# Kernel optimization log

Hardware: AMD Instinct MI355X
Metric: run time of the kernel (lower is better)

Reference implementation:

```python
import jax
import jax.numpy as jnp
from jax import lax
import numpy as np

D_MODEL = 1024
BATCH = 32
SEQ = 2048
DEPTH = 4

GRID_W = 64
N_MIXERS = 3
HEAD_DIM = 64
D_FF = 4 * D_MODEL
D_PLE = 256
NA_HEADS = D_MODEL // HEAD_DIM
NA_KH_MAX = 8
NA_KW = 16
GQA_HEADS = D_MODEL // HEAD_DIM
GQA_KV_HEADS = GQA_HEADS // 4
GQA_GROUP = GQA_HEADS // GQA_KV_HEADS
Q_BLOCK = 128
ROPE_THETA = 10000.0
ML_HEADS = 8
ML_DV = D_MODEL // ML_HEADS
ML_DQK = ML_DV // 2
ML_CHUNK = 64
N_A = (DEPTH + N_MIXERS - 1) // N_MIXERS
N_B = (DEPTH + N_MIXERS - 2) // N_MIXERS
N_C = DEPTH // N_MIXERS
DN_ALPHA = (2 * DEPTH) ** 0.25
DN_BETA = (8 * DEPTH) ** -0.25
EPS = 1e-6


def layer_norm(x, g, b):
    xf = x.astype(jnp.float32)
    mu = jnp.mean(xf, -1, keepdims=True)
    var = jnp.mean(jnp.square(xf - mu), -1, keepdims=True)
    return ((xf - mu) * lax.rsqrt(var + EPS) * g.astype(jnp.float32) + b.astype(jnp.float32)).astype(x.dtype)


def rms_norm(x, g):
    xf = x.astype(jnp.float32)
    return xf * lax.rsqrt(jnp.mean(jnp.square(xf), -1, keepdims=True) + EPS) * g.astype(jnp.float32)


def neighborhood_attention(x, w_qkv, rpb, w_o):
    bsz, seq, _ = x.shape
    rows = seq // GRID_W
    kh = min(NA_KH_MAX, rows)
    qkv = (x @ w_qkv).reshape(bsz, rows, GRID_W, 3, NA_HEADS, HEAD_DIM)
    q = qkv[:, :, :, 0] * HEAD_DIM ** -0.5
    k = qkv[:, :, :, 1]
    v = qkv[:, :, :, 2]
    col = np.arange(GRID_W)
    c0 = np.clip(col - NA_KW // 2, 0, GRID_W - NA_KW)
    col_in = (col[None, :] >= c0[:, None]) & (col[None, :] < c0[:, None] + NA_KW)
    dc = np.clip(col[None, :] - col[:, None], 1 - NA_KW, NA_KW - 1) + NA_KW - 1

    def row_block(r):
        r0 = jnp.clip(r - kh // 2, 0, rows - kh)
        q_r = lax.dynamic_index_in_dim(q, r, axis=1, keepdims=False)
        k_b = lax.dynamic_slice_in_dim(k, r0, kh, axis=1)
        v_b = lax.dynamic_slice_in_dim(v, r0, kh, axis=1)
        s = jnp.einsum('bqhd,bakhd->bhqak', q_r, k_b, preferred_element_type=jnp.float32)
        dr = r0 + jnp.arange(kh) - r + NA_KH_MAX - 1
        bias = rpb[:, dr[None, :, None], dc[:, None, :]].astype(jnp.float32)
        s = jnp.where(col_in[:, None, :], s + bias, -jnp.inf)
        pr = jax.nn.softmax(s, axis=(-2, -1))
        return jnp.einsum('bhqak,bakhd->bqhd', pr.astype(v.dtype), v_b)

    out = lax.map(row_block, jnp.arange(rows))
    return jnp.moveaxis(out, 0, 1).reshape(bsz, seq, D_MODEL) @ w_o


def axial_rope_tables(seq):
    t = jnp.arange(seq)
    row = (t // GRID_W).astype(jnp.float32)
    col = (t % GRID_W).astype(jnp.float32)
    n_pairs = HEAD_DIM // 4
    inv = ROPE_THETA ** (-jnp.arange(n_pairs, dtype=jnp.float32) / n_pairs)
    ang = jnp.concatenate([row[:, None] * inv, col[:, None] * inv], -1)
    return jnp.cos(ang), jnp.sin(ang)


def apply_rope(x, cos, sin):
    shape = (x.shape[1],) + (1,) * (x.ndim - 3) + (cos.shape[-1],)
    c = cos.reshape(shape)
    s = sin.reshape(shape)
    x0, x1 = x[..., 0::2], x[..., 1::2]
    return jnp.stack([x0 * c - x1 * s, x0 * s + x1 * c], -1).reshape(x.shape)


def gqa_axial(x, w_qkv, q_norm, k_norm, w_o):
    bsz, seq, _ = x.shape
    kvd = GQA_KV_HEADS * HEAD_DIM
    qkv = x @ w_qkv
    q = qkv[..., :D_MODEL].reshape(bsz, seq, GQA_KV_HEADS, GQA_GROUP, HEAD_DIM)
    k = qkv[..., D_MODEL:D_MODEL + kvd].reshape(bsz, seq, GQA_KV_HEADS, HEAD_DIM)
    v = qkv[..., D_MODEL + kvd:].reshape(bsz, seq, GQA_KV_HEADS, HEAD_DIM)
    cos, sin = axial_rope_tables(seq)
    q = (apply_rope(rms_norm(q, q_norm), cos, sin) * HEAD_DIM ** -0.5).astype(x.dtype)
    k = apply_rope(rms_norm(k, k_norm), cos, sin).astype(x.dtype)
    n_blk = seq // Q_BLOCK
    qb = jnp.moveaxis(q.reshape(bsz, n_blk, Q_BLOCK, GQA_KV_HEADS, GQA_GROUP, HEAD_DIM), 1, 0)

    def block(q_blk):
        s = jnp.einsum('bqkgd,bskd->bkgqs', q_blk, k, preferred_element_type=jnp.float32)
        pr = jax.nn.softmax(s, axis=-1)
        return jnp.einsum('bkgqs,bskd->bqkgd', pr.astype(v.dtype), v)

    out = lax.map(block, qb)
    return jnp.moveaxis(out, 0, 1).reshape(bsz, seq, D_MODEL) @ w_o


def mlstm_scan(q, k, v, log_i, log_f):
    bsz, nh, seq, dqk = q.shape
    dv = v.shape[-1]
    nc, L = seq // ML_CHUNK, ML_CHUNK
    qc, kc, vc = [jnp.moveaxis(a.reshape(bsz, nh, nc, L, a.shape[-1]), 2, 0) for a in (q, k, v)]
    ic, fc = [jnp.moveaxis(a.reshape(bsz, nh, nc, L), 2, 0) for a in (log_i, log_f)]
    tri = jnp.tril(jnp.ones((L, L), bool))

    def step(carry, xs):
        C, n, m = carry
        q_, k_, v_, li, lf = xs
        b = jnp.cumsum(lf, axis=-1)
        d = jnp.where(tri, b[..., :, None] - b[..., None, :] + li[..., None, :], -jnp.inf)
        inter = b + m[..., None]
        m_t = jnp.maximum(jnp.max(d, -1), inter)
        w = jnp.exp(d - m_t[..., None])
        s_inter = jnp.exp(inter - m_t)
        qk = jnp.einsum('bhtd,bhsd->bhts', q_, k_) * w
        num = s_inter[..., None] * jnp.einsum('bhtd,bhdv->bhtv', q_, C) + jnp.einsum('bhts,bhsv->bhtv', qk, v_)
        den = s_inter * jnp.einsum('bhtd,bhd->bht', q_, n) + jnp.sum(qk, -1)
        h = num / jnp.maximum(jnp.abs(den), jnp.exp(-m_t))[..., None]
        b_last = b[..., -1]
        g = b_last[..., None] - b + li
        m_new = jnp.maximum(b_last + m, jnp.max(g, -1))
        decay = jnp.exp(b_last + m - m_new)
        wk = jnp.exp(g - m_new[..., None])[..., None] * k_
        C_new = decay[..., None, None] * C + jnp.einsum('bhsd,bhsv->bhdv', wk, v_)
        n_new = decay[..., None] * n + jnp.sum(wk, -2)
        return (C_new, n_new, m_new), h

    init = (jnp.zeros((bsz, nh, dqk, dv), jnp.float32), jnp.zeros((bsz, nh, dqk), jnp.float32),
            jnp.zeros((bsz, nh), jnp.float32))
    _, h = lax.scan(step, init, (qc, kc, vc, ic, fc))
    return jnp.moveaxis(h, 0, 2).reshape(bsz, nh, seq, dv)


def mlstm_mixer(x, w_in, b_gates, norm_g, w_o):
    bsz, seq, _ = x.shape
    qk_w = ML_HEADS * ML_DQK
    z = x @ w_in

    def heads(a, dh):
        return a.reshape(bsz, seq, ML_HEADS, dh).transpose(0, 2, 1, 3).astype(jnp.float32)

    q = heads(z[..., :qk_w], ML_DQK) * ML_DQK ** -0.5
    k = heads(z[..., qk_w:2 * qk_w], ML_DQK)
    v = heads(z[..., 2 * qk_w:2 * qk_w + D_MODEL], ML_DV)
    o = jax.nn.sigmoid(z[..., 2 * qk_w + D_MODEL:2 * qk_w + 2 * D_MODEL].astype(jnp.float32))
    gates = (z[..., 2 * qk_w + 2 * D_MODEL:].astype(jnp.float32) + b_gates.astype(jnp.float32))
    gates = gates.reshape(bsz, seq, 4, ML_HEADS).transpose(2, 0, 3, 1)
    i_fw, f_fw, i_bw, f_bw = gates[0], gates[1], gates[2], gates[3]
    h_fw = mlstm_scan(q, k, v, i_fw, jax.nn.log_sigmoid(f_fw))
    flip = lambda a: jnp.flip(a, axis=2)
    h_bw = flip(mlstm_scan(flip(q), flip(k), flip(v), flip(i_bw), flip(jax.nn.log_sigmoid(f_bw))))
    h = (h_fw + h_bw).transpose(0, 2, 1, 3)
    h = rms_norm(h, norm_g.reshape(ML_HEADS, ML_DV)).reshape(bsz, seq, D_MODEL)
    return (o * h).astype(x.dtype) @ w_o


def setup_inputs(seed: int = 0) -> dict:
    key = jax.random.key(seed)
    ks = jax.random.split(key, 24)
    f32 = jnp.float32

    def dense(k, shape, scale=1.0):
        return jax.random.normal(k, shape, f32) * (shape[-2] ** -0.5) * scale

    def gain(k, shape):
        return 1.0 + 0.02 * jax.random.normal(k, shape, f32)

    def small(k, shape):
        return 0.02 * jax.random.normal(k, shape, f32)

    x = jax.random.normal(ks[0], (BATCH, SEQ, D_MODEL), f32)
    p = jax.random.normal(ks[1], (DEPTH, BATCH, SEQ, D_PLE), f32)
    na_scale = jnp.concatenate([jnp.ones((2 * D_MODEL,), f32), jnp.full((D_MODEL,), DN_BETA, f32)])
    na_w_qkv = dense(ks[2], (N_A, D_MODEL, 3 * D_MODEL)) * na_scale
    na_rpb = small(ks[3], (N_A, NA_HEADS, 2 * NA_KH_MAX - 1, 2 * NA_KW - 1))
    na_w_o = dense(ks[4], (N_A, D_MODEL, D_MODEL), DN_BETA)
    kvd = GQA_KV_HEADS * HEAD_DIM
    gq_scale = jnp.concatenate([jnp.ones((D_MODEL + kvd,), f32), jnp.full((kvd,), DN_BETA, f32)])
    gq_w_qkv = dense(ks[5], (N_B, D_MODEL, D_MODEL + 2 * kvd)) * gq_scale
    gq_q_norm = gain(ks[6], (N_B, HEAD_DIM))
    gq_k_norm = gain(ks[7], (N_B, HEAD_DIM))
    gq_w_o = dense(ks[8], (N_B, D_MODEL, D_MODEL), DN_BETA)
    ml_cols = 2 * ML_HEADS * ML_DQK + 2 * D_MODEL + 4 * ML_HEADS
    ml_w_in = dense(ks[9], (N_C, D_MODEL, ml_cols))
    f_bias = jnp.linspace(3.0, 6.0, ML_HEADS, dtype=f32)
    zero_b = jnp.zeros((ML_HEADS,), f32)
    ml_b_gates = (0.1 * jax.random.normal(ks[10], (N_C, 4, ML_HEADS), f32)
                  + jnp.stack([zero_b, f_bias, zero_b, f_bias])).reshape(N_C, 4 * ML_HEADS)
    ml_norm_g = gain(ks[11], (N_C, D_MODEL))
    ml_w_o = dense(ks[12], (N_C, D_MODEL, D_MODEL), DN_BETA)
    ln1_g = gain(ks[13], (DEPTH, D_MODEL))
    ln1_b = small(ks[14], (DEPTH, D_MODEL))
    w_ff1 = dense(ks[15], (DEPTH, D_MODEL, D_FF))
    w_ff2 = dense(ks[16], (DEPTH, D_FF, D_MODEL), DN_BETA)
    ln2_g = gain(ks[17], (DEPTH, D_MODEL))
    ln2_b = small(ks[18], (DEPTH, D_MODEL))
    w_ple_gate = dense(ks[19], (DEPTH, D_MODEL, D_MODEL))
    w_ple_proj = dense(ks[20], (DEPTH, D_PLE, D_MODEL), DN_BETA)
    return {'x': x, 'p': p, 'na_w_qkv': na_w_qkv, 'na_rpb': na_rpb, 'na_w_o': na_w_o,
            'gq_w_qkv': gq_w_qkv, 'gq_q_norm': gq_q_norm, 'gq_k_norm': gq_k_norm, 'gq_w_o': gq_w_o,
            'ml_w_in': ml_w_in, 'ml_b_gates': ml_b_gates, 'ml_norm_g': ml_norm_g, 'ml_w_o': ml_w_o,
            'ln1_g': ln1_g, 'ln1_b': ln1_b, 'w_ff1': w_ff1, 'w_ff2': w_ff2, 'ln2_g': ln2_g, 'ln2_b': ln2_b,
            'w_ple_gate': w_ple_gate, 'w_ple_proj': w_ple_proj}


def reference(x, p, na_w_qkv, na_rpb, na_w_o, gq_w_qkv, gq_q_norm, gq_k_norm, gq_w_o,
              ml_w_in, ml_b_gates, ml_norm_g, ml_w_o, ln1_g, ln1_b, w_ff1, w_ff2, ln2_g, ln2_b,
              w_ple_gate, w_ple_proj):
    for i in range(DEPTH):
        kind, j = i % N_MIXERS, i // N_MIXERS
        if kind == 0:
            mix = neighborhood_attention(x, na_w_qkv[j], na_rpb[j], na_w_o[j])
        elif kind == 1:
            mix = gqa_axial(x, gq_w_qkv[j], gq_q_norm[j], gq_k_norm[j], gq_w_o[j])
        else:
            mix = mlstm_mixer(x, ml_w_in[j], ml_b_gates[j], ml_norm_g[j], ml_w_o[j])
        x = layer_norm(DN_ALPHA * x + mix, ln1_g[i], ln1_b[i])
        hid = jnp.square(jax.nn.relu(x @ w_ff1[i]))
        ple = jax.nn.sigmoid(x @ w_ple_gate[i]) * (p[i] @ w_ple_proj[i])
        x = layer_norm(DN_ALPHA * x + hid @ w_ff2[i] + ple, ln2_g[i], ln2_b[i])
    return x
```

## Files before the change

### kernel.hip

```cpp
#include <hip/hip_runtime.h>
#include <hip/hip_cooperative_groups.h>
#include <cstdio>
#include <cstdint>
namespace cg = cooperative_groups;
namespace pg8 {
#define PG8_LAS __attribute__((address_space(3)))
typedef unsigned short bf16_t;
typedef short bf16x8 __attribute__((ext_vector_type(8)));
typedef float f32x4 __attribute__((ext_vector_type(4)));
typedef unsigned u32x4 __attribute__((ext_vector_type(4)));
constexpr int BM = 256, BK = 64, HALF = 128, HTB = HALF * BK * 2  , STAGE_BYTES = 8 * HTB, NXCD = 8, WGM = 8;

__host__ __device__ __forceinline__ int lds_byte(int r, int c) { const int st = (r >> 4) * 2 + (c >> 5), rr = r & 15, cc = c & 31, ob = rr * 64 + cc * 2; return st * 1024 + (ob ^ (((ob >> 9) & 1) << 5)); }
__host__ __device__ __forceinline__ void stage_rc(int b, int& R, int& C) { const int st = b / 1024, sb = b % 1024, swz = sb ^ (((sb >> 9) & 1) << 5); R = (st >> 1) * 16 + swz / 64; C = (st & 1) * 32 + (swz % 64) / 2; }
__host__ __device__ __forceinline__ int perm32(int rho) { const int n = rho >> 4, i = rho & 15; return 8 * (i >> 2) + 4 * n + (i & 3); }

struct Unit { int pm, pn; };
struct Gemm { const bf16_t* A; const bf16_t* Bt; int M, N, K; };

struct StaticOrder {
    int nM, nN, nwg, G, c;
    __host__ __device__ void init(int M, int N, int G_, int c_) { nM = M / BM; nN = N / BM; nwg = nM * nN; G = G_; c = c_; }
    __host__ __device__ bool next(int i, Unit& u) const {
        const long L = (long)i * G + c; if (L >= nwg) return false;
// ... 480 lines not shown
constexpr size_t WS_O = 698 * MiB;
constexpr size_t WS_PP = 826 * MiB;
constexpr size_t WS_H = 282 * MiB;
constexpr size_t WS_END = 954 * MiB;
constexpr int LDS_BYTES = 163840, LDS_CTL = LDS_BYTES - 512;

#define GAS __attribute__((address_space(1)))
#define LAS __attribute__((address_space(3)))
typedef unsigned short bf16;
typedef unsigned v4u __attribute__((ext_vector_type(4)));
typedef float f32x4 __attribute__((ext_vector_type(4)));
typedef short bf16x8 __attribute__((ext_vector_type(8)));
#define LDS_WAIT() asm volatile("s_waitcnt lgkmcnt(0)" ::: "memory")
typedef float f32x2_t_ __attribute__((ext_vector_type(2))); typedef __bf16 bf16x2_t_ __attribute__((ext_vector_type(2)));
__device__ __forceinline__ unsigned pk2(float lo, float hi) { const f32x2_t_ v = {lo, hi}; const bf16x2_t_ b = __builtin_convertvector(v, bf16x2_t_); return __builtin_bit_cast(unsigned, b); }
__device__ __forceinline__ unsigned f2bf(float f) { return pk2(f, f) & 0xffffu; }
__device__ __forceinline__ float bf2f(unsigned short h) { return __uint_as_float(((unsigned)h) << 16); }
__device__ __forceinline__ f32x4 mfma16(bf16x8 a, bf16x8 b, f32x4 c) { return __builtin_amdgcn_mfma_f32_16x16x32_bf16(a, b, c, 0, 0, 0); }
__device__ __forceinline__ float wave_sum(float v) {
#pragma unroll
    for (int o = 1; o < 64; o <<= 1) v += __shfl_xor(v, o);
    return v;
}

struct Args { const float* in[21]; float* out; unsigned char* ws; int skip, pad; };

__device__ __forceinline__ void p0_transpose_item(const float* W, int K, int N, bf16* WT, int row_off, LAS float* scr, int item, int lane) {
    const int nblk = N / 32, kb = item / nblk, nb = item % nblk, k0 = 64 * kb, n0 = 32 * nb;
#pragma unroll
    for (int i = 0; i < 32; ++i) { const int kk = 2 * i + (lane >> 5); scr[kk * 33 + (lane & 31)] = W[(size_t)(k0 + kk) * N + n0 + (lane & 31)]; }
    LDS_WAIT(); asm volatile("" ::: "memory");
    const int c = lane & 7;
#pragma unroll
    for (int j = 0; j < 4; ++j) { const int n = (lane >> 3) + 8 * j; const LAS float* s = scr + (8 * c) * 33 + n;
        v4u o; o.x = pk2(s[0 * 33], s[1 * 33]); o.y = pk2(s[2 * 33], s[3 * 33]); o.z = pk2(s[4 * 33], s[5 * 33]); o.w = pk2(s[6 * 33], s[7 * 33]);
        *(v4u*)(WT + (size_t)(row_off + n0 + n) * K + k0 + 8 * c) = o; }
    LDS_WAIT(); asm volatile("" ::: "memory");
}
struct WDesc { const float* src; int K, N; bf16* dst; int row_off; };
__device__ __forceinline__ WDesc wdesc(const Args& a, int idx) {
    const int l = idx / 6, kind = idx % 6; WDesc w; unsigned char* ws = a.ws;
    if (kind == 0) { w.K = 1024; w.row_off = 0; w.dst = (bf16*)(ws + WS_WIN + (size_t)l * 7 * MiB);
        if (l == 0) { w.src = a.in[2]; w.N = 3072; } else if (l == 1) { w.src = a.in[5]; w.N = 1536; } else if (l == 2) { w.src = a.in[9]; w.N = 3104; } else { w.src = a.in[2] + (size_t)1024 * 3072; w.N = 3072; } }
    else if (kind == 1) { w.K = 1024; w.N = 1024; w.row_off = 0; w.dst = (bf16*)(ws + WS_WO + (size_t)l * 2 * MiB);
        w.src = (l == 0) ? a.in[4] : (l == 1) ? a.in[8] : (l == 2) ? a.in[12] : a.in[4] + (size_t)1024 * 1024; }
    else if (kind == 2) { w.K = 1024; w.N = 4096; w.row_off = 0; w.dst = (bf16*)(ws + WS_W1G + (size_t)l * 10 * MiB); w.src = a.in[15] + (size_t)l * 1024 * 4096; }
    else if (kind == 3) { w.K = 1024; w.N = 1024; w.row_off = 4096; w.dst = (bf16*)(ws + WS_W1G + (size_t)l * 10 * MiB); w.src = a.in[19] + (size_t)l * 1024 * 1024; }
    else if (kind == 4) { w.K = 4096; w.N = 1024; w.row_off = 0; w.dst = (bf16*)(ws + WS_W2 + (size_t)l * 8 * MiB); w.src = a.in[16] + (size_t)l * 4096 * 1024; }
    else { w.K = 256; w.N = 1024; w.row_off = 0; w.dst = (bf16*)(ws + WS_WP + (size_t)l * (MiB / 2)); w.src = a.in[20] + (size_t)l * 256 * 1024; }
    return w;
}
__device__ __forceinline__ void cvt_rows(const float* src, bf16* dst, size_t n, int G) {
    const size_t nth = (size_t)G * 512, n8 = n / 8;
    for (size_t i = (size_t)blockIdx.x * 512 + threadIdx.x; i < n8; i += nth) {
        const f32x4 a = *(const f32x4*)(src + i * 8), b = *(const f32x4*)(src + i * 8 + 4);
        v4u o; o.x = pk2(a[0], a[1]); o.y = pk2(a[2], a[3]); o.z = pk2(b[0], b[1]); o.w = pk2(b[2], b[3]);
        *(v4u*)(dst + i * 8) = o; }
}
__device__ __forceinline__ void prologue_phase(const Args& a, LAS unsigned char* lds, int G) {
    const int tid = threadIdx.x, lane = tid & 63, wave = tid >> 6;
    LAS float* scr = (LAS float*)(lds + wave * 16384);
    const int gw = blockIdx.x * NWAVES + wave, NGW = G * NWAVES;
    for (int idx = 0; idx < 24; ++idx) { const WDesc w = wdesc(a, idx); const int nitems = (w.K / 64) * (w.N / 32);
        for (int it = gw; it < nitems; it += NGW) p0_transpose_item(w.src, w.K, w.N, w.dst, w.row_off, scr, it, lane); }
    {
        v4u* z = (v4u*)((bf16*)(a.ws + WS_WIN + (size_t)2 * 7 * MiB) + (size_t)3104 * 1024); const size_t n16 = (size_t)224 * 1024 * 2 / 16;
        for (size_t i = (size_t)blockIdx.x * 512 + tid; i < n16; i += (size_t)G * 512) z[i] = (v4u){0u, 0u, 0u, 0u}; }
    cvt_rows(a.in[0], (bf16*)(a.ws + WS_XN), (size_t)M * D, G);
    cvt_rows(a.in[1], (bf16*)(a.ws + WS_PB), (size_t)M * DPLE, G);
}
__device__ __forceinline__ void ln_phase_bf(bf16* X, const float* g, const float* bta, float* outf, int G) {
    const int lane = threadIdx.x & 63, wave = threadIdx.x >> 6; const int gw = blockIdx.x * NWAVES + wave, NGW = G * NWAVES;
    f32x4 gv[4], bv[4];
#pragma unroll
    for (int j = 0; j < 4; ++j) { const int c = (j >> 1) * 512 + 8 * lane + (j & 1) * 4; gv[j] = *(const f32x4*)(g + c); bv[j] = *(const f32x4*)(bta + c); }
    for (int m = gw; m < M; m += NGW) {
        bf16* xr = X + (size_t)m * D + 8 * lane;
        const v4u r0 = *(const v4u*)xr, r1 = *(const v4u*)(xr + 512);
        f32x4 v[4];
        v[0] = (f32x4){__uint_as_float(r0.x << 16), __uint_as_float(r0.x & 0xffff0000u), __uint_as_float(r0.y << 16), __uint_as_float(r0.y & 0xffff0000u)};
        v[1] = (f32x4){__uint_as_float(r0.z << 16), __uint_as_float(r0.z & 0xffff0000u), __uint_as_float(r0.w << 16), __uint_as_float(r0.w & 0xffff0000u)};
        v[2] = (f32x4){__uint_as_float(r1.x << 16), __uint_as_float(r1.x & 0xffff0000u), __uint_as_float(r1.y << 16), __uint_as_float(r1.y & 0xffff0000u)};
        v[3] = (f32x4){__uint_as_float(r1.z << 16), __uint_as_float(r1.z & 0xffff0000u), __uint_as_float(r1.w << 16), __uint_as_float(r1.w & 0xffff0000u)};
        float s = 0.f;
#pragma unroll
        for (int j = 0; j < 4; ++j) s += (v[j][0] + v[j][1]) + (v[j][2] + v[j][3]);
        const float mean = wave_sum(s) * (1.f / D); float s2 = 0.f;
#pragma unroll
        for (int j = 0; j < 4; ++j) { v[j] = v[j] - mean; s2 += (v[j][0] * v[j][0] + v[j][1] * v[j][1]) + (v[j][2] * v[j][2] + v[j][3] * v[j][3]); }
        const float rstd = 1.f / sqrtf(wave_sum(s2) * (1.f / D) + LN_EPS);
#pragma unroll
        for (int j = 0; j < 4; ++j) v[j] = v[j] * rstd * gv[j] + bv[j];
        if (outf) { float* o = outf + (size_t)m * D + 8 * lane; *(f32x4*)o = v[0]; *(f32x4*)(o + 4) = v[1]; *(f32x4*)(o + 512) = v[2]; *(f32x4*)(o + 516) = v[3]; }
        else { *(v4u*)xr = (v4u){pk2(v[0][0], v[0][1]), pk2(v[0][2], v[0][3]), pk2(v[1][0], v[1][1]), pk2(v[1][2], v[1][3])};
               *(v4u*)(xr + 512) = (v4u){pk2(v[2][0], v[2][1]), pk2(v[2][2], v[2][3]), pk2(v[3][0], v[3][1]), pk2(v[3][2], v[3][3])}; }
    }
}

__device__ __forceinline__ void ln_rows32(bf16* X, int row0, const float* g, const float* bta, float* outf) {
    const int lane = threadIdx.x & 63;
    f32x4 gv[4], bv[4];
#pragma unroll
    for (int j = 0; j < 4; ++j) { const int c = (j >> 1) * 512 + 8 * lane + (j & 1) * 4; gv[j] = *(const f32x4*)(g + c); bv[j] = *(const f32x4*)(bta + c); }
    for (int it = 0; it < 8; ++it) {
        v4u r0[4], r1[4];
#pragma unroll
        for (int q = 0; q < 4; ++q) { const bf16* xr = X + (size_t)(row0 + it * 4 + q) * D + 8 * lane; r0[q] = *(const v4u*)xr; r1[q] = *(const v4u*)(xr + 512); }
#pragma unroll
        for (int q = 0; q < 4; ++q) {
            f32x4 v[4];
// ... 100 lines not shown
                            const int dc = min(max(kc - c + 15, 0), 30); const float bias = rp[dr * 31 + dc] * 1.4426950408889634f; bt[ai][cb][j] = valid ? bias : -INFINITY; } } }
            f32x4 sc[4][2]; float mx = -INFINITY;
#pragma unroll
            for (int ai = 0; ai < 4; ++ai) { const int slot = (r0 + half * 4 + ai) & 7;
#pragma unroll
                for (int cb = 0; cb < 2; ++cb) { const int kidx = slot * 64 + kc0 + cb * 16 + l15; const LAS unsigned char* ka = Kimg + kidx * 128;
                    const bf16x8 k0 = *(const LAS bf16x8*)(ka + ((quad ^ (kidx & 7)) * 16)), k1 = *(const LAS bf16x8*)(ka + (((quad + 4) ^ (kidx & 7)) * 16));
                    f32x4 acc = {0.f, 0.f, 0.f, 0.f}; acc = mfma16(k0, qf0, acc); acc = mfma16(k1, qf1, acc);
                    acc = acc + bt[ai][cb];
                    mx = fmaxf(fmaxf(fmaxf(mx, acc[0]), fmaxf(acc[1], acc[2])), acc[3]); sc[ai][cb] = acc; } }
            mx = fmaxf(mx, __shfl_xor(mx, 16)); mx = fmaxf(mx, __shfl_xor(mx, 32));
            float sum = 0.f;
#pragma unroll
            for (int ai = 0; ai < 4; ++ai)
#pragma unroll
                for (int cb = 0; cb < 2; ++cb)
#pragma unroll
                    for (int j = 0; j < 4; ++j) { const float p = __builtin_amdgcn_exp2f(sc[ai][cb][j] - mx); sc[ai][cb][j] = p; sum += p; }
            sum += __shfl_xor(sum, 16); sum += __shfl_xor(sum, 32);
            f32x4 o[4];
#pragma unroll
            for (int db = 0; db < 4; ++db) o[db] = (f32x4){0.f, 0.f, 0.f, 0.f};
#pragma unroll
            for (int ai = 0; ai < 4; ++ai) { const int slot = (r0 + half * 4 + ai) & 7;
                const v4u pw = {pk2(sc[ai][0][0], sc[ai][0][1]), pk2(sc[ai][0][2], sc[ai][0][3]), pk2(sc[ai][1][0], sc[ai][1][1]), pk2(sc[ai][1][2], sc[ai][1][3])};
                const bf16x8 pb = __builtin_bit_cast(bf16x8, pw);
                const int ch = (kc0 >> 2) + quad;
#pragma unroll
                for (int db = 0; db < 4; ++db) { const LAS unsigned char* va = Vimg + (slot * 64 + db * 16 + l15) * 128;
                    const u64_t lo = *(const LAS u64_t*)(va + ((ch ^ l15) * 8)), hi = *(const LAS u64_t*)(va + (((ch + 4) ^ l15) * 8));
                    const v4u vw = {(unsigned)lo, (unsigned)(lo >> 32), (unsigned)hi, (unsigned)(hi >> 32)};
                    o[db] = mfma16(__builtin_bit_cast(bf16x8, vw), pb, o[db]); } }
            if (half == 1) { LAS float* s = scr + jq * 18 * 64 + lane; s[0] = mx; s[64] = sum;
#pragma unroll
                for (int db = 0; db < 4; ++db)
#pragma unroll
                    for (int j = 0; j < 4; ++j) s[(2 + db * 4 + j) * 64] = o[db][j]; }
            __syncthreads();
            if (half == 0) { const LAS float* s = scr + jq * 18 * 64 + lane; const float m1 = s[0], l1 = s[64];
                const float m = fmaxf(mx, m1), f0 = __builtin_amdgcn_exp2f(mx - m), f1 = __builtin_amdgcn_exp2f(m1 - m); const float inv = 1.0f / (sum * f0 + l1 * f1);
                const float g0 = f0 * inv, g1 = f1 * inv;
                bf16* op = O + (tokb + r * 64 + c) * 1024 + h * 64 + quad * 4;
#pragma unroll
                for (int db = 0; db < 4; ++db) { float v[4];
#pragma unroll
                    for (int j = 0; j < 4; ++j) v[j] = o[db][j] * g0 + s[(2 + db * 4 + j) * 64] * g1;
                    *(u64_t*)(op + db * 16) = (u64_t)pk2(v[0], v[1]) | ((u64_t)pk2(v[2], v[3]) << 32); } }
            if (slide) NA_STAGE_WRITE(nk, nv, r0 & 7);
            __syncthreads();
        }
#undef NA_STAGE_WRITE
    }
}
__device__ __forceinline__ void gq_normrope_phase(bf16* QKV, const float* qn, const float* kn, int G) {
    const size_t total = (size_t)M * 20 * 8, nth = (size_t)G * 512;
    for (size_t g = (size_t)blockIdx.x * 512 + threadIdx.x; g < total; g += nth) {
        const size_t item = g >> 3; const int l8 = (int)(g & 7); const size_t tok = item / 20; const int hv = (int)(item % 20);
        bf16* p = QKV + tok * 1536 + hv * 64 + l8 * 8;
        const v4u raw = *(const v4u*)p; const unsigned rw[4] = {raw.x, raw.y, raw.z, raw.w};
        float x[8]; float ss = 0.f;
#pragma unroll
        for (int e = 0; e < 4; ++e) { x[2 * e] = __uint_as_float(rw[e] << 16); x[2 * e + 1] = __uint_as_float(rw[e] & 0xffff0000u); ss += x[2 * e] * x[2 * e] + x[2 * e + 1] * x[2 * e + 1]; }
        ss += __shfl_xor(ss, 1); ss += __shfl_xor(ss, 2); ss += __shfl_xor(ss, 4);
        const float rinv = 1.0f / sqrtf(ss * (1.f / 64.f) + 1e-6f);
        const float* gvec = ((hv < 16) ? qn : kn) + l8 * 8;
        const int s = (int)(tok & 2047), row = s >> 6, col = s & 63;
        const float scale = (hv < 16) ? (0.125f * 1.4426950408889634f) : 1.0f;
        unsigned ow[4];
#pragma unroll
        for (int pr = 0; pr < 4; ++pr) { const int i = l8 * 4 + pr; const float pos = (float)((i < 16) ? row : col); const int fi = i & 15;
            const float inv = exp2f(-(float)fi * (13.287712379549449f / 16.f)); const float ang = pos * inv;
            float rev = ang * 0.15915494309189535f; rev -= rintf(rev);
            const float sn = __builtin_amdgcn_sinf(rev), cs = __builtin_amdgcn_cosf(rev);
            const float x0 = x[2 * pr] * rinv * gvec[2 * pr], x1 = x[2 * pr + 1] * rinv * gvec[2 * pr + 1];
            ow[pr] = pk2((x0 * cs - x1 * sn) * scale, (x0 * sn + x1 * cs) * scale); }
        *(v4u*)p = (v4u){ow[0], ow[1], ow[2], ow[3]};
    }
}
__device__ __forceinline__ f32x4 tile_mma64(const LAS bf16* A, int arow0, const LAS bf16* Bt, int brow0, f32x4 acc, int l15, int quad) {
    const LAS bf16* ap = A + (arow0 + l15) * 72 + quad * 8; const LAS bf16* bp = Bt + (brow0 + l15) * 72 + quad * 8;
    acc = mfma16(*(const LAS bf16x8*)ap, *(const LAS bf16x8*)bp, acc);
    acc = mfma16(*(const LAS bf16x8*)(ap + 32), *(const LAS bf16x8*)(bp + 32), acc);
    return acc;
}
__device__ __forceinline__ void ml_phase(const bf16* Z, const float* gates, const float* norm_g, bf16* HFW, bf16* O, LAS unsigned char* lds, int G) {
    const int tid = threadIdx.x, lane = tid & 63, wave = tid >> 6, l15 = lane & 15, quad = lane >> 4;
    LAS bf16* Qs = (LAS bf16*)(lds);
    LAS bf16* Ks = (LAS bf16*)(lds + 9216);
    LAS bf16* Vt = (LAS bf16*)(lds + 18432);
    LAS bf16* Kt = (LAS bf16*)(lds + 39168);
    LAS bf16* Ct = (LAS bf16*)(lds + 48384);
    LAS bf16* As = (LAS bf16*)(lds + 69120);
    LAS float* Hs = (LAS float*)(lds + 78336);
    LAS float* vec = (LAS float*)(lds + 112128);
    for (int unit = blockIdx.x; unit < 256; unit += G) {
        const int b = unit >> 3, h = unit & 7; const size_t tokb = (size_t)b * 2048;
        for (int dir = 0; dir < 2; ++dir) {
            for (int i = tid; i < 144 * 72; i += 512) Ct[i] = 0;
            for (int i = tid; i < 16 * 72; i += 512) Vt[128 * 72 + i] = (i < 72) ? (bf16)0x3F80 : (bf16)0;
            f32x4 cst[4], cst8 = {0.f, 0.f, 0.f, 0.f};
#pragma unroll
            for (int i = 0; i < 4; ++i) cst[i] = (f32x4){0.f, 0.f, 0.f, 0.f};
            float m_run = 0.f;
            const int t8 = tid >> 3, ch = tid & 7;
#define ML_TOK(cs_, t_) (tokb + (size_t)(dir == 0 ? (cs_) * 64 + (t_) : 2047 - ((cs_) * 64 + (t_))))
            v4u pq, pk; bf16x8 pv[2]; float pli = 0.f, pf = 0.f;
#define ML_FETCH(cs_) do { const bf16* zr_ = Z + ML_TOK(cs_, t8) * 3072; pq = *(const v4u*)(zr_ + h * 64 + ch * 8); pk = *(const v4u*)(zr_ + 512 + h * 64 + ch * 8); \
                pv[0] = *(const bf16x8*)(zr_ + 1024 + h * 128 + ch * 8); pv[1] = *(const bf16x8*)(zr_ + 1024 + h * 128 + (ch + 8) * 8); \
                if (wave == 0) { const size_t tk_ = ML_TOK(cs_, lane); pli = gates[tk_ * 32 + dir * 16 + h]; pf = gates[tk_ * 32 + dir * 16 + 8 + h]; } } while (0)
            ML_FETCH(0);
            __syncthreads();
            for (int cs = 0; cs < 32; ++cs) {
                const size_t tok8 = ML_TOK(cs, t8);
                {
                    *(LAS v4u*)(Qs + t8 * 72 + ch * 8) = pq;
                    *(LAS v4u*)(Ks + t8 * 72 + ch * 8) = pk;
#pragma unroll
                    for (int i = 0; i < 2; ++i) { const int c16 = ch + 8 * i;
#pragma unroll
                        for (int e = 0; e < 8; ++e) Vt[(c16 * 8 + e) * 72 + t8] = (bf16)pv[i][e]; }
                }
                const float li = pli, f = pf;
                if (cs + 1 < 32) ML_FETCH(cs + 1);
                v4u hf0 = {0u, 0u, 0u, 0u}, hf1 = {0u, 0u, 0u, 0u}, og0 = {0u, 0u, 0u, 0u}, og1 = {0u, 0u, 0u, 0u};
                if (dir == 1) { const bf16* hp = HFW + tok8 * 1024 + h * 128 + ch * 16; hf0 = *(const v4u*)hp; hf1 = *(const v4u*)(hp + 8);
                    const bf16* og = Z + tok8 * 3072 + 2048 + h * 128 + ch * 16; og0 = *(const v4u*)og; og1 = *(const v4u*)(og + 8); }
                if (wave == 0) {
                    const float lf = fminf(f, 0.f) - log1pf(__expf(-fabsf(f)));
                    float bs = lf;
#pragma unroll
                    for (int o = 1; o < 64; o <<= 1) { const float y = __shfl_up(bs, o); if (lane >= o) bs += y; }
                    const float u = li - bs; float pm = u;
#pragma unroll
                    for (int o = 1; o < 64; o <<= 1) { const float y = __shfl_up(pm, o); if (lane >= o) pm = fmaxf(pm, y); }
                    const float Mt = fmaxf(pm, m_run), sint = __expf(m_run - Mt), mt = bs + Mt;
                    vec[lane] = u; vec[64 + lane] = Mt; vec[128 + lane] = sint; vec[192 + lane] = __expf(-mt);
                    m_run = __shfl(mt, 63);
                }
                __syncthreads();
                {
                    const int tb = wave >> 1;
#pragma unroll
                    for (int i = 0; i < 2; ++i) { const int sb = 2 * (wave & 1) + i;
                        f32x4 acc = {0.f, 0.f, 0.f, 0.f}; if (sb <= tb) acc = tile_mma64(Qs, tb * 16, Ks, sb * 16, acc, l15, quad);
                        const int s = sb * 16 + l15; const float us = vec[s];
#pragma unroll
                        for (int j = 0; j < 4; ++j) { const int t = tb * 16 + 4 * quad + j; const float w = (s <= t) ? __expf(us - vec[64 + t]) : 0.f; As[t * 72 + s] = (bf16)f2bf(acc[j] * w); } }
                    const float w63 = __expf(vec[t8] - vec[64 + 63]);
                    const bf16x8 kk = *(const LAS bf16x8*)(Ks + t8 * 72 + ch * 8);
#pragma unroll
                    for (int e = 0; e < 8; ++e) Kt[(ch * 8 + e) * 72 + t8] = (bf16)f2bf(bf2f((bf16)kk[e]) * w63);
                }
                __syncthreads();
                {
#pragma unroll
                    for (int tb = 0; tb < 4; ++tb) { const f32x4 z4 = {0.f, 0.f, 0.f, 0.f};
                        const f32x4 ah = tile_mma64(As, tb * 16, Vt, wave * 16, z4, l15, quad), ag = tile_mma64(Qs, tb * 16, Ct, wave * 16, z4, l15, quad);
#pragma unroll
                        for (int j = 0; j < 4; ++j) { const int t = tb * 16 + 4 * quad + j; Hs[t * 132 + wave * 16 + l15] = vec[128 + t] * ag[j] + ah[j]; } }
                    if (wave < 4) { const int tb = wave; const f32x4 z4 = {0.f, 0.f, 0.f, 0.f};
                        const f32x4 ah = tile_mma64(As, tb * 16, Vt, 128, z4, l15, quad), ag = tile_mma64(Qs, tb * 16, Ct, 128, z4, l15, quad);
                        if (l15 == 0) {
#pragma unroll
                            for (int j = 0; j < 4; ++j) { const int t = tb * 16 + 4 * quad + j; vec[256 + t] = vec[128 + t] * ag[j] + ah[j]; } } }
                }
                __syncthreads();
                {
                    const float decay = vec[128 + 63];
#pragma unroll
                    for (int db = 0; db < 4; ++db) { cst[db] = tile_mma64(Vt, wave * 16, Kt, db * 16, cst[db] * decay, l15, quad);
#pragma unroll
                        for (int j = 0; j < 4; ++j) Ct[(wave * 16 + 4 * quad + j) * 72 + db * 16 + l15] = (bf16)f2bf(cst[db][j]); }
                    if (wave < 4) { cst8 = tile_mma64(Vt, 128, Kt, wave * 16, cst8 * decay, l15, quad);
#pragma unroll
                        for (int j = 0; j < 4; ++j) Ct[(128 + 4 * quad + j) * 72 + wave * 16 + l15] = (bf16)f2bf(cst8[j]); }
                    const float dn = fmaxf(fabsf(vec[256 + t8]), vec[192 + t8]); const float rd = 1.0f / dn;
                    float hv[16];
#pragma unroll
                    for (int e = 0; e < 16; ++e) hv[e] = Hs[t8 * 132 + ch * 16 + e] * rd;
                    const size_t ho = tok8 * 1024 + h * 128 + ch * 16;
                    if (dir == 0) {
                        v4u w0, w1; w0.x = pk2(hv[0], hv[1]); w0.y = pk2(hv[2], hv[3]); w0.z = pk2(hv[4], hv[5]); w0.w = pk2(hv[6], hv[7]);
                        w1.x = pk2(hv[8], hv[9]); w1.y = pk2(hv[10], hv[11]); w1.z = pk2(hv[12], hv[13]); w1.w = pk2(hv[14], hv[15]);
                        *(v4u*)(HFW + ho) = w0; *(v4u*)(HFW + ho + 8) = w1;
                    } else {
                        const unsigned fw[8] = {hf0.x, hf0.y, hf0.z, hf0.w, hf1.x, hf1.y, hf1.z, hf1.w};
                        float ss = 0.f;
#pragma unroll
                        for (int e = 0; e < 8; ++e) { hv[2 * e] += __uint_as_float(fw[e] << 16); hv[2 * e + 1] += __uint_as_float(fw[e] & 0xffff0000u); ss += hv[2 * e] * hv[2 * e] + hv[2 * e + 1] * hv[2 * e + 1]; }
                        ss += __shfl_xor(ss, 1); ss += __shfl_xor(ss, 2); ss += __shfl_xor(ss, 4);
                        const float rinv = 1.0f / sqrtf(ss * (1.f / 128.f) + 1e-6f);
                        const unsigned gw_[8] = {og0.x, og0.y, og0.z, og0.w, og1.x, og1.y, og1.z, og1.w};
                        const float* ng = norm_g + h * 128 + ch * 16;
                        unsigned ow[8];
#pragma unroll
                        for (int e = 0; e < 8; ++e) { const float o0 = 1.0f / (1.0f + __expf(-__uint_as_float(gw_[e] << 16))), o1 = 1.0f / (1.0f + __expf(-__uint_as_float(gw_[e] & 0xffff0000u)));
                            ow[e] = pk2(hv[2 * e] * rinv * ng[2 * e] * o0, hv[2 * e + 1] * rinv * ng[2 * e + 1] * o1); }
                        *(v4u*)(O + ho) = (v4u){ow[0], ow[1], ow[2], ow[3]}; *(v4u*)(O + ho + 8) = (v4u){ow[4], ow[5], ow[6], ow[7]};
                    }
                }
                __syncthreads();
            }
#undef ML_FETCH
#undef ML_TOK
        }
    }
}
#define RLX_AGENT __ATOMIC_RELAXED, __HIP_MEMORY_SCOPE_AGENT
#define XB_TMO      128
#define XB_XCNT(j)  (256  + 64 * (j))
#define XB_XSUB(j)  (1280 + 64 * (j))
#define XB_XGEN(j)  (2304 + 64 * (j))
#define XB_TOP      3328
#define XB_TOPGEN   3392
#define XCD_BAR_WORDS 3456
#define XB_SPIN_CAP (1u << 18)

__device__ __forceinline__ unsigned xb_ld(unsigned* p)              { return __hip_atomic_load(p, __ATOMIC_RELAXED, __HIP_MEMORY_SCOPE_AGENT); }
__device__ __forceinline__ unsigned xb_add(unsigned* p, unsigned v) { return __hip_atomic_fetch_add(p, v, __ATOMIC_RELAXED, __HIP_MEMORY_SCOPE_AGENT); }
__device__ __forceinline__ unsigned xb_xcc_id() { return (unsigned)__builtin_amdgcn_s_getreg((3 << 11) | 20) & 0xFu; }
#define XB_SPIN(cond, bar) do { unsigned _sp = 0; while (cond) { __builtin_amdgcn_s_sleep(1); \
    if ((++_sp & 255u) == 0u) { if (xb_ld(&(bar)[XB_TMO])) break; if (_sp > XB_SPIN_CAP) { atomicAdd(&(bar)[XB_TMO], 1u); break; } } } } while (0)

struct XcdBarrier {
    unsigned* bar; unsigned x;
    volatile LAS unsigned* st;
// ... 36 lines not shown
            if (og + 1u == (tg + 1u) * nx) xb_add(&bar[XB_TOPGEN], 1u);
            else XB_SPIN(xb_ld(&bar[XB_TOPGEN]) == tg, bar);
            __builtin_amdgcn_fence(__ATOMIC_ACQUIRE, "agent");
            xb_add(&bar[XB_XGEN(b.x)], 1u);
            asm volatile("s_waitcnt vmcnt(0)" ::: "memory");
        } else {
            XB_SPIN(xb_ld(&bar[XB_XGEN(b.x)]) == gen, bar);
            __builtin_amdgcn_fence(__ATOMIC_ACQUIRE, "agent");
            asm volatile("s_waitcnt vmcnt(0)" ::: "memory");
        }
    }
    __syncthreads();
}

#define GSYNC() xcd_barrier(bar)
#define SKIP(bit) ((skipmask >> (bit)) & 1)
template <int L> __device__ __forceinline__ void layer_program(const Args& a, LAS unsigned char* lds, unsigned char* lds_raw, const int G, const XcdBarrier& bar, const int skipmask) {
    constexpr int kind = L % 3;
    unsigned char* ws = a.ws;
    bf16* XN = (bf16*)(ws + WS_XN); bf16* QKV = (bf16*)(ws + WS_QKV); bf16* OB = (bf16*)(ws + WS_O); bf16* PP = (bf16*)(ws + WS_PP); bf16* HB = (bf16*)(ws + WS_H);
    if (!SKIP(1)) { const bf16* Win = (const bf16*)(ws + WS_WIN + (size_t)L * 7 * MiB);
        if constexpr (kind == 2) { pg8::Gemm g{XN, Win, M, 3328, D}; pg8::StaticOrder S; S.init(M, 3328, G, (int)blockIdx.x);
            pg8::EpiMl E{QKV, (float*)(ws + WS_GATES), a.in[10]};
            pg8::gemm_phase<pg8::EpiMl, pg8::StaticOrder, true, true>(lds, g, S, E); }
        else { constexpr int N = (kind == 0) ? 3072 : 1536; pg8::Gemm g{XN, Win, M, N, D}; pg8::StaticOrder S; S.init(M, N, G, (int)blockIdx.x);
            pg8::EpiPlain E{QKV, N, (kind == 0) ? 1024 : 0, 0.125f * 1.4426950408889634f};
            pg8::gemm_phase<pg8::EpiPlain, pg8::StaticOrder, true, true>(lds, g, S, E); } }
    if (!SKIP(2)) { pg8::Gemm g{(const bf16*)(ws + WS_PB), (const bf16*)(ws + WS_WP + (size_t)L * (MiB / 2)), M, D, DPLE}; pg8::StaticOrder S; S.init(M, D, G, (int)blockIdx.x);
        pg8::EpiPlain E{PP, D, 0, 1.f};
        pg8::gemm_phase<pg8::EpiPlain, pg8::StaticOrder, true, true>(lds, g, S, E); }
    GSYNC();
    if constexpr (kind == 1) { if (!SKIP(3)) gq_normrope_phase(QKV, a.in[6], a.in[7], G); GSYNC(); }
    if (!SKIP(4)) {
        if constexpr (kind == 0) na_phase(QKV, a.in[3] + (size_t)(L / 3) * 16 * 15 * 31, OB, lds, G);
        else if constexpr (kind == 1) { const attn_body::AttnTensors AT{(const attn_body::bf16*)QKV, (const attn_body::bf16*)(QKV + 1024), (const attn_body::bf16*)(QKV + 1280), (attn_body::bf16*)OB};
            const attn_body::StaticOrder S(G, (int)blockIdx.x); attn_body::attn_phase<attn_body::StaticOrder>((char*)lds_raw, AT, S); }
        else ml_phase(QKV, (const float*)(ws + WS_GATES), a.in[11], (bf16*)a.out, OB, lds, G);
    }
    GSYNC();
    if (!SKIP(5)) { pg8::Gemm g{OB, (const bf16*)(ws + WS_WO + (size_t)L * 2 * MiB), M, D, D};
        PanelLnOrder S; S.nM = M / 256; S.G = G; S.c = (int)blockIdx.x; S.X = XN; S.g = a.in[13] + (size_t)L * D; S.bta = a.in[14] + (size_t)L * D; S.outf = nullptr;
        pg8::EpiResidBf E{XN, nullptr, DN_ALPHA};
        pg8::gemm_phase<pg8::EpiResidBf, PanelLnOrder, true, true>(lds, g, S, E); }
    GSYNC();
    if (!SKIP(7)) { if constexpr (L + 1 < DEPTH) cvt_rows(a.in[1] + (size_t)(L + 1) * M * DPLE, (bf16*)(ws + WS_PB), (size_t)M * DPLE, G);
        pg8::Gemm g{XN, (const bf16*)(ws + WS_W1G + (size_t)L * 10 * MiB), M, FF + D, D}; pg8::StaticOrder S; S.init(M, FF + D, G, (int)blockIdx.x);
        pg8::EpiFf1 E{HB, PP};
        pg8::gemm_phase<pg8::EpiFf1, pg8::StaticOrder, true, true>(lds, g, S, E); }
    GSYNC();
    if (!SKIP(8)) { pg8::Gemm g{HB, (const bf16*)(ws + WS_W2 + (size_t)L * 8 * MiB), M, D, FF}; pg8::StaticOrder S; S.init(M, D, G, (int)blockIdx.x);
        pg8::EpiResidBf E{XN, PP, DN_ALPHA};
        pg8::gemm_phase<pg8::EpiResidBf, pg8::StaticOrder, true, true>(lds, g, S, E); }
    GSYNC();
    if (!SKIP(9)) ln_phase_bf(XN, a.in[17] + (size_t)L * D, a.in[18] + (size_t)L * D, (L + 1 < DEPTH) ? nullptr : a.out, G);
    if constexpr (L + 1 < DEPTH) GSYNC();
}
__global__ void __launch_bounds__(NWAVES * 64, 2) fwd_megakernel(Args a) {
    extern __shared__ __attribute__((aligned(16))) unsigned char lds_raw[];
    LAS unsigned char* lds = (LAS unsigned char*)lds_raw;
    cg::grid_group grid = cg::this_grid();
    const int G = gridDim.x;
    { volatile LAS unsigned* z = (volatile LAS unsigned*)(lds + LDS_CTL); if (threadIdx.x < 64) z[threadIdx.x] = 0u; }
    __syncthreads();
    const XcdBarrier bar = xcd_barrier_post((unsigned*)a.ws + 4096, (volatile LAS unsigned*)(lds + LDS_CTL + 64));
#ifdef PROBE_SKIP
#ifndef PROBE_LAYERS
#define PROBE_LAYERS 15
#endif
    {
        const int skipmask = a.skip;
        if (!SKIP(0)) prologue_phase(a, lds, G);
        GSYNC();
        if ((PROBE_LAYERS >> 0) & 1) layer_program<0>(a, lds, lds_raw, G, bar, skipmask); GSYNC();
        if ((PROBE_LAYERS >> 1) & 1) layer_program<1>(a, lds, lds_raw, G, bar, skipmask); GSYNC();
        if ((PROBE_LAYERS >> 2) & 1) layer_program<2>(a, lds, lds_raw, G, bar, skipmask); GSYNC();
        if ((PROBE_LAYERS >> 3) & 1) layer_program<3>(a, lds, lds_raw, G, bar, skipmask); GSYNC();
    }
#endif
    {
        const int skipmask = a.pad;
        if (!SKIP(0)) prologue_phase(a, lds, G);
        grid.sync();
        layer_program<0>(a, lds, lds_raw, G, bar, skipmask);
        layer_program<1>(a, lds, lds_raw, G, bar, skipmask);
        layer_program<2>(a, lds, lds_raw, G, bar, skipmask);
        layer_program<3>(a, lds, lds_raw, G, bar, skipmask);
    }
}
#undef SKIP

extern "C" void kernel_launch(void* const* d_in, const int* in_sizes, int n_in, void* d_out, int out_size, void* d_ws, size_t ws_size, hipStream_t stream) {
    static int grid = 0;
    if (grid == 0) {
        if (n_in != 21 || out_size != M * D || ws_size < WS_END) { fprintf(stderr, "kernel_launch: unexpected shapes (n_in %d, out %d, ws %zu)\n", n_in, out_size, ws_size); grid = -1; return; }
        int dev = 0, cus = 0, per_cu = 0;
        hipGetDevice(&dev); hipDeviceGetAttribute(&cus, hipDeviceAttributeMultiprocessorCount, dev);
        if (hipFuncSetAttribute((const void*)fwd_megakernel, hipFuncAttributeMaxDynamicSharedMemorySize, LDS_BYTES) != hipSuccess) { fprintf(stderr, "kernel_launch: hipFuncSetAttribute failed\n"); grid = -1; return; }
        if (hipOccupancyMaxActiveBlocksPerMultiprocessor(&per_cu, (const void*)fwd_megakernel, NWAVES * 64, LDS_BYTES) != hipSuccess || per_cu < 1) per_cu = 1;
        (void)hipGetLastError();
        grid = cus * per_cu;
        fprintf(stderr, "kernel_launch: grid %d (cus %d x %d)\n", grid, cus, per_cu);
    }
    if (grid < 0) return;
    Args a{};
    for (int i = 0; i < 21; ++i) a.in[i] = (const float*)d_in[i];
    a.out = (float*)d_out; a.ws = (unsigned char*)d_ws;
#ifdef PROBE_SKIP
// ... 11 lines not shown
```

Before: 9.472 ms.

## Batch loads in elementwise phases, swizzle mLSTM LDS tiles, use row-block LayerNorm

The fp32-to-bf16 conversion and the GQA norm/rope phases now issue four independent global loads per thread before computing, so more memory requests are in flight at once. The mLSTM Vt and Kt transposed tiles move from a padded 72-element stride to an unpadded 64-element stride with an XOR swizzle, read through a new swizzled fragment helper, to cut LDS bank conflicts and save space. The final LayerNorm phase switches to a per-wave 32-row routine (ln_rows32). Together these add register pressure and extra index arithmetic, and the swizzle must match exactly between writers and readers.

```diff
diff --git a/kernel.hip b/kernel.hip
--- a/kernel.hip
+++ b/kernel.hip
@@ -556,10 +556,14 @@
 }
 __device__ __forceinline__ void cvt_rows(const float* src, bf16* dst, size_t n, int G) {
     const size_t nth = (size_t)G * 512, n8 = n / 8;
-    for (size_t i = (size_t)blockIdx.x * 512 + threadIdx.x; i < n8; i += nth) {
-        const f32x4 a = *(const f32x4*)(src + i * 8), b = *(const f32x4*)(src + i * 8 + 4);
-        v4u o; o.x = pk2(a[0], a[1]); o.y = pk2(a[2], a[3]); o.z = pk2(b[0], b[1]); o.w = pk2(b[2], b[3]);
-        *(v4u*)(dst + i * 8) = o; }
+    for (size_t i0 = (size_t)blockIdx.x * 512 + threadIdx.x; i0 < n8; i0 += 4 * nth) {
+        f32x4 a[4], b[4];
+#pragma unroll
+        for (int q = 0; q < 4; ++q) { const size_t i = i0 + q * nth; if (i < n8) { a[q] = *(const f32x4*)(src + i * 8); b[q] = *(const f32x4*)(src + i * 8 + 4); } }
+#pragma unroll
+        for (int q = 0; q < 4; ++q) { const size_t i = i0 + q * nth; if (i < n8) { v4u o; o.x = pk2(a[q][0], a[q][1]); o.y = pk2(a[q][2], a[q][3]); o.z = pk2(b[q][0], b[q][1]); o.w = pk2(b[q][2], b[q][3]);
+            *(v4u*)(dst + i * 8) = o; } }
+    }
 }
 __device__ __forceinline__ void prologue_phase(const Args& a, LAS unsigned char* lds, int G) {
     const int tid = threadIdx.x, lane = tid & 63, wave = tid >> 6;
@@ -766,30 +770,39 @@
 #undef NA_STAGE_WRITE
     }
 }
+__device__ __forceinline__ void gq_normrope_item(bf16* QKV, const float* qn, const float* kn, size_t g, const v4u raw) {
+    const size_t item = g >> 3; const int l8 = (int)(g & 7); const size_t tok = item / 20; const int hv = (int)(item % 20);
+    bf16* p = QKV + tok * 1536 + hv * 64 + l8 * 8;
+    const unsigned rw[4] = {raw.x, raw.y, raw.z, raw.w};
+    float x[8]; float ss = 0.f;
+#pragma unroll
+    for (int e = 0; e < 4; ++e) { x[2 * e] = __uint_as_float(rw[e] << 16); x[2 * e + 1] = __uint_as_float(rw[e] & 0xffff0000u); ss += x[2 * e] * x[2 * e] + x[2 * e + 1] * x[2 * e + 1]; }
+    ss += __shfl_xor(ss, 1); ss += __shfl_xor(ss, 2); ss += __shfl_xor(ss, 4);
+    const float rinv = 1.0f / sqrtf(ss * (1.f / 64.f) + 1e-6f);
+    const float* gvec = ((hv < 16) ? qn : kn) + l8 * 8;
+    const int s = (int)(tok & 2047), row = s >> 6, col = s & 63;
+    const float scale = (hv < 16) ? (0.125f * 1.4426950408889634f) : 1.0f;
+    unsigned ow[4];
+#pragma unroll
+    for (int pr = 0; pr < 4; ++pr) { const int i = l8 * 4 + pr; const float pos = (float)((i < 16) ? row : col); const int fi = i & 15;
+        const float inv = exp2f(-(float)fi * (13.287712379549449f / 16.f)); const float ang = pos * inv;
+        float rev = ang * 0.15915494309189535f; rev -= rintf(rev);
+        const float sn = __builtin_amdgcn_sinf(rev), cs = __builtin_amdgcn_cosf(rev);
+        const float x0 = x[2 * pr] * rinv * gvec[2 * pr], x1 = x[2 * pr + 1] * rinv * gvec[2 * pr + 1];
+        ow[pr] = pk2((x0 * cs - x1 * sn) * scale, (x0 * sn + x1 * cs) * scale); }
+    *(v4u*)p = (v4u){ow[0], ow[1], ow[2], ow[3]};
+}
 __device__ __forceinline__ void gq_normrope_phase(bf16* QKV, const float* qn, const float* kn, int G) {
     const size_t total = (size_t)M * 20 * 8, nth = (size_t)G * 512;
-    for (size_t g = (size_t)blockIdx.x * 512 + threadIdx.x; g < total; g += nth) {
-        const size_t item = g >> 3; const int l8 = (int)(g & 7); const size_t tok = item / 20; const int hv = (int)(item % 20);
-        bf16* p = QKV + tok * 1536 + hv * 64 + l8 * 8;
-        const v4u raw = *(const v4u*)p; const unsigned rw[4] = {raw.x, raw.y, raw.z, raw.w};
-        float x[8]; float ss = 0.f;
-#pragma unroll
-        for (int e = 0; e < 4; ++e) { x[2 * e] = __uint_as_float(rw[e] << 16); x[2 * e + 1] = __uint_as_float(rw[e] & 0xffff0000u); ss += x[2 * e] * x[2 * e] + x[2 * e + 1] * x[2 * e + 1]; }
-        ss += __shfl_xor(ss, 1); ss += __shfl_xor(ss, 2); ss += __shfl_xor(ss, 4);
-        const float rinv = 1.0f / sqrtf(ss * (1.f / 64.f) + 1e-6f);
-        const float* gvec = ((hv < 16) ? qn : kn) + l8 * 8;
-        const int s = (int)(tok & 2047), row = s >> 6, col = s & 63;
-        const float scale = (hv < 16) ? (0.125f * 1.4426950408889634f) : 1.0f;
-        unsigned ow[4];
-#pragma unroll
-        for (int pr = 0; pr < 4; ++pr) { const int i = l8 * 4 + pr; const float pos = (float)((i < 16) ? row : col); const int fi = i & 15;
-            const float inv = exp2f(-(float)fi * (13.287712379549449f / 16.f)); const float ang = pos * inv;
-            float rev = ang * 0.15915494309189535f; rev -= rintf(rev);
-            const float sn = __builtin_amdgcn_sinf(rev), cs = __builtin_amdgcn_cosf(rev);
-            const float x0 = x[2 * pr] * rinv * gvec[2 * pr], x1 = x[2 * pr + 1] * rinv * gvec[2 * pr + 1];
-            ow[pr] = pk2((x0 * cs - x1 * sn) * scale, (x0 * sn + x1 * cs) * scale); }
-        *(v4u*)p = (v4u){ow[0], ow[1], ow[2], ow[3]};
-    }
+    size_t g = (size_t)blockIdx.x * 512 + threadIdx.x;
+    for (; g + 3 * nth < total; g += 4 * nth) {
+        v4u raw[4];
+#pragma unroll
+        for (int q = 0; q < 4; ++q) { const size_t gi = g + q * nth; const size_t item = gi >> 3; raw[q] = *(const v4u*)(QKV + (item / 20) * 1536 + (item % 20) * 64 + (gi & 7) * 8); }
+#pragma unroll
+        for (int q = 0; q < 4; ++q) gq_normrope_item(QKV, qn, kn, g + q * nth, raw[q]);
+    }
+    for (; g < total; g += nth) { const size_t item = g >> 3; const v4u raw = *(const v4u*)(QKV + (item / 20) * 1536 + (item % 20) * 64 + (g & 7) * 8); gq_normrope_item(QKV, qn, kn, g, raw); }
 }
 __device__ __forceinline__ f32x4 tile_mma64(const LAS bf16* A, int arow0, const LAS bf16* Bt, int brow0, f32x4 acc, int l15, int quad) {
     const LAS bf16* ap = A + (arow0 + l15) * 72 + quad * 8; const LAS bf16* bp = Bt + (brow0 + l15) * 72 + quad * 8;
@@ -797,6 +810,10 @@
     acc = mfma16(*(const LAS bf16x8*)(ap + 32), *(const LAS bf16x8*)(bp + 32), acc);
     return acc;
 }
+__device__ __forceinline__ bf16x8 ml_fp(const LAS bf16* base, int row, int chunk) { return *(const LAS bf16x8*)(base + row * 72 + chunk * 8); }
+__device__ __forceinline__ bf16x8 ml_fs(const LAS bf16* base, int row, int chunk) { return *(const LAS bf16x8*)((const LAS unsigned char*)base + row * 128 + ((chunk ^ (row & 7) ^ ((row >> 3) & 7)) * 16)); }
+#define ML_TILE(acc_, FA, A_, ar_, FB, B_, br_) do { const int ra_ = (ar_) + l15, rb_ = (br_) + l15; \
+    acc_ = mfma16(FA(A_, ra_, quad), FB(B_, rb_, quad), acc_); acc_ = mfma16(FA(A_, ra_, quad + 4), FB(B_, rb_, quad + 4), acc_); } while (0)
 __device__ __forceinline__ void ml_phase(const bf16* Z, const float* gates, const float* norm_g, bf16* HFW, bf16* O, LAS unsigned char* lds, int G) {
     const int tid = threadIdx.x, lane = tid & 63, wave = tid >> 6, l15 = lane & 15, quad = lane >> 4;
     LAS bf16* Qs = (LAS bf16*)(lds);
@@ -811,7 +828,7 @@
         const int b = unit >> 3, h = unit & 7; const size_t tokb = (size_t)b * 2048;
         for (int dir = 0; dir < 2; ++dir) {
             for (int i = tid; i < 144 * 72; i += 512) Ct[i] = 0;
-            for (int i = tid; i < 16 * 72; i += 512) Vt[128 * 72 + i] = (i < 72) ? (bf16)0x3F80 : (bf16)0;
+            for (int i = tid; i < 16 * 64; i += 512) Vt[128 * 64 + i] = (i < 64) ? (bf16)0x3F80 : (bf16)0;
             f32x4 cst[4], cst8 = {0.f, 0.f, 0.f, 0.f};
 #pragma unroll
             for (int i = 0; i < 4; ++i) cst[i] = (f32x4){0.f, 0.f, 0.f, 0.f};
@@ -832,7 +849,7 @@
 #pragma unroll
                     for (int i = 0; i < 2; ++i) { const int c16 = ch + 8 * i;
 #pragma unroll
-                        for (int e = 0; e < 8; ++e) Vt[(c16 * 8 + e) * 72 + t8] = (bf16)pv[i][e]; }
+                        for (int e = 0; e < 8; ++e) Vt[(c16 * 8 + e) * 64 + ((((t8 >> 3) ^ e ^ ch) & 7) * 8) + (t8 & 7)] = (bf16)pv[i][e]; }
                 }
                 const float li = pli, f = pf;
                 if (cs + 1 < 32) ML_FETCH(cs + 1);
@@ -856,24 +873,24 @@
                     const int tb = wave >> 1;
 #pragma unroll
                     for (int i = 0; i < 2; ++i) { const int sb = 2 * (wave & 1) + i;
-                        f32x4 acc = {0.f, 0.f, 0.f, 0.f}; if (sb <= tb) acc = tile_mma64(Qs, tb * 16, Ks, sb * 16, acc, l15, quad);
+                        f32x4 acc = {0.f, 0.f, 0.f, 0.f}; if (sb <= tb) ML_TILE(acc, ml_fp, Qs, tb * 16, ml_fp, Ks, sb * 16);
                         const int s = sb * 16 + l15; const float us = vec[s];
 #pragma unroll
                         for (int j = 0; j < 4; ++j) { const int t = tb * 16 + 4 * quad + j; const float w = (s <= t) ? __expf(us - vec[64 + t]) : 0.f; As[t * 72 + s] = (bf16)f2bf(acc[j] * w); } }
                     const float w63 = __expf(vec[t8] - vec[64 + 63]);
                     const bf16x8 kk = *(const LAS bf16x8*)(Ks + t8 * 72 + ch * 8);
 #pragma unroll
-                    for (int e = 0; e < 8; ++e) Kt[(ch * 8 + e) * 72 + t8] = (bf16)f2bf(bf2f((bf16)kk[e]) * w63);
+                    for (int e = 0; e < 8; ++e) Kt[(ch * 8 + e) * 64 + ((((t8 >> 3) ^ e ^ ch) & 7) * 8) + (t8 & 7)] = (bf16)f2bf(bf2f((bf16)kk[e]) * w63);
                 }
                 __syncthreads();
                 {
 #pragma unroll
                     for (int tb = 0; tb < 4; ++tb) { const f32x4 z4 = {0.f, 0.f, 0.f, 0.f};
-                        const f32x4 ah = tile_mma64(As, tb * 16, Vt, wave * 16, z4, l15, quad), ag = tile_mma64(Qs, tb * 16, Ct, wave * 16, z4, l15, quad);
+                        f32x4 ah = z4, ag = z4; ML_TILE(ah, ml_fp, As, tb * 16, ml_fs, Vt, wave * 16); ML_TILE(ag, ml_fp, Qs, tb * 16, ml_fp, Ct, wave * 16);
 #pragma unroll
                         for (int j = 0; j < 4; ++j) { const int t = tb * 16 + 4 * quad + j; Hs[t * 132 + wave * 16 + l15] = vec[128 + t] * ag[j] + ah[j]; } }
                     if (wave < 4) { const int tb = wave; const f32x4 z4 = {0.f, 0.f, 0.f, 0.f};
-                        const f32x4 ah = tile_mma64(As, tb * 16, Vt, 128, z4, l15, quad), ag = tile_mma64(Qs, tb * 16, Ct, 128, z4, l15, quad);
+                        f32x4 ah = z4, ag = z4; ML_TILE(ah, ml_fp, As, tb * 16, ml_fs, Vt, 128); ML_TILE(ag, ml_fp, Qs, tb * 16, ml_fp, Ct, 128);
                         if (l15 == 0) {
 #pragma unroll
                             for (int j = 0; j < 4; ++j) { const int t = tb * 16 + 4 * quad + j; vec[256 + t] = vec[128 + t] * ag[j] + ah[j]; } } }
@@ -882,10 +899,10 @@
                 {
                     const float decay = vec[128 + 63];
 #pragma unroll
-                    for (int db = 0; db < 4; ++db) { cst[db] = tile_mma64(Vt, wave * 16, Kt, db * 16, cst[db] * decay, l15, quad);
+                    for (int db = 0; db < 4; ++db) { cst[db] = cst[db] * decay; ML_TILE(cst[db], ml_fs, Vt, wave * 16, ml_fs, Kt, db * 16);
 #pragma unroll
                         for (int j = 0; j < 4; ++j) Ct[(wave * 16 + 4 * quad + j) * 72 + db * 16 + l15] = (bf16)f2bf(cst[db][j]); }
-                    if (wave < 4) { cst8 = tile_mma64(Vt, 128, Kt, wave * 16, cst8 * decay, l15, quad);
+                    if (wave < 4) { cst8 = cst8 * decay; ML_TILE(cst8, ml_fs, Vt, 128, ml_fs, Kt, wave * 16);
 #pragma unroll
                         for (int j = 0; j < 4; ++j) Ct[(128 + 4 * quad + j) * 72 + wave * 16 + l15] = (bf16)f2bf(cst8[j]); }
                     const float dn = fmaxf(fabsf(vec[256 + t8]), vec[192 + t8]); const float rd = 1.0f / dn;
@@ -1028,7 +1045,8 @@
         pg8::EpiResidBf E{XN, PP, DN_ALPHA};
         pg8::gemm_phase<pg8::EpiResidBf, pg8::StaticOrder, true, true>(lds, g, S, E); }
     GSYNC();
-    if (!SKIP(9)) ln_phase_bf(XN, a.in[17] + (size_t)L * D, a.in[18] + (size_t)L * D, (L + 1 < DEPTH) ? nullptr : a.out, G);
+    if (!SKIP(9)) { for (int r0 = ((int)blockIdx.x * NWAVES + (int)(threadIdx.x >> 6)) * 32; r0 < M; r0 += G * NWAVES * 32)
+            ln_rows32(XN, r0, a.in[17] + (size_t)L * D, a.in[18] + (size_t)L * D, (L + 1 < DEPTH) ? nullptr : a.out); }
     if constexpr (L + 1 < DEPTH) GSYNC();
 }
 __global__ void __launch_bounds__(NWAVES * 64, 2) fwd_megakernel(Args a) {
```

After: 9.458 ms. About the same (-0.1%).
